# Performance work log

Hardware: AMD Instinct MI355X
Metric: run time of the kernel (lower is better)

The kernel has to match this reference:

```python
"""One hybrid autoregressive decoder layer: Hymba-style parallel head groups (multi-head latent attention + mLSTM matrix memory), a dense SwiGLU FFN, RMSNorm pre-normalisation and adaLN conditioning.

Inputs:
  x          (BATCH, SEQ, D_MODEL) float32  residual stream
  c          (BATCH, D_MODEL)      float32  per-sequence conditioning vector
  positions  (BATCH, SEQ)          int32    token positions (rotary phase)
  per-layer parameters are stacked on a leading DEPTH axis.
Output:
  (BATCH, SEQ, D_MODEL) float32
Per layer:
  h_a = RMSNorm(x) * (1 + scale_a) + shift_a
  x  <- x + gate_a * W_out [ headnorm(MLA(h_a)) ; headnorm(mLSTM(h_a)) ]
  h_f = RMSNorm(x) * (1 + scale_f) + shift_f
  x  <- x + gate_f * SwiGLU(h_f)
then one final RMSNorm.
"""
import jax
import jax.numpy as jnp
from jax import lax
import numpy as np

D_MODEL = 1024
BATCH = 8
SEQ = 4096
DEPTH = 1

MLA_HEADS = 8
MLA_NOPE = 64
MLA_ROPE = 32
MLA_V = 64
MLA_Q_RANK = 384
MLA_KV_RANK = 256
ROPE_THETA = 10000.0
Q_BLOCK = 128
M_HEADS = 4
M_DK = 64
M_DV = 128
M_CHUNK = 64
CONV_W = 4
F_BIAS_LO = 3.0
F_BIAS_HI = 6.0
MLA_OUT = MLA_HEADS * MLA_V
M_OUT = M_HEADS * M_DV
D_MIX = MLA_OUT + M_OUT
D_FF = ((-(-8 * D_MODEL // 3)) + 255) // 256 * 256
IN_SPLITS = (MLA_Q_RANK, MLA_KV_RANK, MLA_ROPE, 2 * M_HEADS * M_DK, M_OUT, M_OUT, M_HEADS, M_HEADS)
D_IN = sum(IN_SPLITS)
IN_OFFSETS = tuple(int(v) for v in np.cumsum(IN_SPLITS)[:-1])
EPS = 1e-6


def rms_norm(x, g):
    xf = x.astype(jnp.float32)
    y = xf * lax.rsqrt(jnp.mean(xf * xf, axis=-1, keepdims=True) + EPS)
    return (y * g.astype(jnp.float32)).astype(x.dtype)


def head_norm(y, g, n_heads):
    b, s, w = y.shape
    yh = y.reshape(b, s, n_heads, w // n_heads)
    return rms_norm(yh, g.reshape(n_heads, w // n_heads)).reshape(b, s, w)


def apply_rope(x, positions):
    half = x.shape[-1] // 2
    inv = ROPE_THETA ** (-jnp.arange(half, dtype=jnp.float32) / half)
    ang = positions.astype(jnp.float32)[..., None] * inv
    cos = jnp.cos(ang)[:, :, None, :]
    sin = jnp.sin(ang)[:, :, None, :]
    xf = x.astype(jnp.float32)
    x1, x2 = xf[..., :half], xf[..., half:]
    return jnp.concatenate([x1 * cos - x2 * sin, x2 * cos + x1 * sin], axis=-1).astype(x.dtype)


def mla(q_lat, kv_lat, kr_lat, positions, g_q, w_uq, g_kv, w_ukv):
    b, s, _ = q_lat.shape
    q = (rms_norm(q_lat, g_q) @ w_uq).reshape(b, s, MLA_HEADS, MLA_NOPE + MLA_ROPE)
    q_nope = q[..., :MLA_NOPE]
    q_rope = apply_rope(q[..., MLA_NOPE:], positions)
    kv = (rms_norm(kv_lat, g_kv) @ w_ukv).reshape(b, s, MLA_HEADS, MLA_NOPE + MLA_V)
    k_nope = kv[..., :MLA_NOPE]
    v = kv[..., MLA_NOPE:]
    k_rope = apply_rope(kr_lat[:, :, None, :], positions)[:, :, 0, :]
    scale = (MLA_NOPE + MLA_ROPE) ** -0.5
    nb = s // Q_BLOCK
    qn_b = q_nope.reshape(b, nb, Q_BLOCK, MLA_HEADS, MLA_NOPE).transpose(1, 0, 2, 3, 4)
    qr_b = q_rope.reshape(b, nb, Q_BLOCK, MLA_HEADS, MLA_ROPE).transpose(1, 0, 2, 3, 4)
    starts = jnp.arange(nb, dtype=jnp.int32) * Q_BLOCK
    kpos = jnp.arange(s, dtype=jnp.int32)

    def block(args):
        qn, qr, start = args
        sc = (jnp.einsum('bqhd,bkhd->bhqk', qn, k_nope, preferred_element_type=jnp.float32)
              + jnp.einsum('bqhr,bkr->bhqk', qr, k_rope, preferred_element_type=jnp.float32)) * scale
        qpos = start + jnp.arange(Q_BLOCK, dtype=jnp.int32)
        causal = kpos[None, :] <= qpos[:, None]
        sc = jnp.where(causal, sc, -jnp.inf)
        p = jax.nn.softmax(sc, axis=-1).astype(v.dtype)
        return jnp.einsum('bhqk,bkhd->bqhd', p, v)

    out = lax.map(block, (qn_b, qr_b, starts))
    return out.transpose(1, 0, 2, 3, 4).reshape(b, s, MLA_HEADS * MLA_V)


def causal_conv(x, w, bias):
    ch = x.shape[-1]
    y = lax.conv_general_dilated(x, w[:, None, :].astype(x.dtype), window_strides=(1,),
                                 padding=[(CONV_W - 1, 0)], dimension_numbers=('NWC', 'WIO', 'NWC'),
                                 feature_group_count=ch)
    return y + bias


def mlstm(q, k, v, o_pre, i_pre, f_pre):
    f32 = jnp.float32
    b, s, h, _ = q.shape
    L = M_CHUNK
    nc = s // L

    def chunk(t):
        return t.reshape(b, nc, L, h, t.shape[-1]).transpose(0, 3, 1, 2, 4)

    qc = chunk(q.astype(f32))
    kc = chunk(k.astype(f32) * (M_DK ** -0.5))
    vc = chunk(v.astype(f32))
    ig = i_pre.astype(f32).reshape(b, nc, L, h).transpose(0, 3, 1, 2)
    lf = jax.nn.log_sigmoid(f_pre.astype(f32)).reshape(b, nc, L, h).transpose(0, 3, 1, 2)
    bcum = jnp.cumsum(lf, axis=-1)
    b_tot = bcum[..., -1]

    g = b_tot[..., None] - bcum + ig
    m_loc = jnp.max(g, axis=-1)
    wgt = jnp.exp(g - m_loc[..., None])
    dC = jnp.einsum('bhcl,bhclv,bhclk->bhcvk', wgt, vc, kc)
    dn = jnp.einsum('bhcl,bhclk->bhck', wgt, kc)

    def step(carry, inp):
        C, n, m = carry
        dC_c, dn_c, ml_c, bt_c = inp
        m_new = jnp.maximum(bt_c + m, ml_c)
        a = jnp.exp(bt_c + m - m_new)
        e = jnp.exp(ml_c - m_new)
        C_new = a[..., None, None] * C + e[..., None, None] * dC_c
        n_new = a[..., None] * n + e[..., None] * dn_c
        return (C_new, n_new, m_new), (C, n, m)

    init = (jnp.zeros((b, h, M_DV, M_DK), f32), jnp.zeros((b, h, M_DK), f32), jnp.zeros((b, h), f32))
    xs = (dC.transpose(2, 0, 1, 3, 4), dn.transpose(2, 0, 1, 3), m_loc.transpose(2, 0, 1), b_tot.transpose(2, 0, 1))
    _, (C0, n0, m0) = lax.scan(step, init, xs)
    C0 = C0.transpose(1, 2, 0, 3, 4)
    n0 = n0.transpose(1, 2, 0, 3)
    m0 = m0.transpose(1, 2, 0)

    causal = jnp.tril(jnp.ones((L, L), dtype=bool))
    logD = jnp.where(causal, bcum[..., :, None] - bcum[..., None, :] + ig[..., None, :], -jnp.inf)
    log_inter = bcum + m0[..., None]
    m_t = jnp.maximum(log_inter, jnp.max(logD, axis=-1))
    Dm = jnp.exp(logD - m_t[..., None])
    inter = jnp.exp(log_inter - m_t)
    sc = jnp.einsum('bhctk,bhcsk->bhcts', qc, kc) * Dm
    num = jnp.einsum('bhcts,bhcsv->bhctv', sc, vc) + inter[..., None] * jnp.einsum('bhctk,bhcvk->bhctv', qc, C0)
    den = jnp.sum(sc, axis=-1) + inter * jnp.einsum('bhctk,bhck->bhct', qc, n0)
    hh = num / jnp.maximum(jnp.abs(den), jnp.exp(-m_t))[..., None]
    hh = hh.transpose(0, 2, 3, 1, 4).reshape(b, s, h * M_DV)
    return (jax.nn.sigmoid(o_pre.astype(f32)) * hh).astype(o_pre.dtype)


def setup_inputs(seed: int = 0) -> dict:
    key = jax.random.key(seed)
    ks = jax.random.split(key, 24)
    f32 = jnp.float32

    def nrm(k, shape, scale):
        return jax.random.normal(k, shape, f32) * scale

    def gain(k, shape):
        return 1.0 + 0.02 * jax.random.normal(k, shape, f32)

    L = DEPTH
    x = nrm(ks[0], (BATCH, SEQ, D_MODEL), 1.0)
    c = nrm(ks[1], (BATCH, D_MODEL), 1.0)
    positions = jnp.broadcast_to(jnp.arange(SEQ, dtype=jnp.int32)[None, :], (BATCH, SEQ))
    w_ada = nrm(ks[2], (L, D_MODEL, 6 * D_MODEL), D_MODEL ** -0.5)
    b_ada = nrm(ks[3], (L, 6 * D_MODEL), 0.02)
    g_mix = gain(ks[4], (L, D_MODEL))
    w_in = nrm(ks[5], (L, D_MODEL, D_IN), D_MODEL ** -0.5)
    g_q = gain(ks[6], (L, MLA_Q_RANK))
    w_uq = nrm(ks[7], (L, MLA_Q_RANK, MLA_HEADS * (MLA_NOPE + MLA_ROPE)), MLA_Q_RANK ** -0.5)
    g_kv = gain(ks[8], (L, MLA_KV_RANK))
    w_ukv = nrm(ks[9], (L, MLA_KV_RANK, MLA_HEADS * (MLA_NOPE + MLA_V)), MLA_KV_RANK ** -0.5)
    conv_w = nrm(ks[10], (L, CONV_W, 2 * M_HEADS * M_DK), CONV_W ** -0.5)
    conv_b = nrm(ks[11], (L, 2 * M_HEADS * M_DK), 0.02)
    i_bias = nrm(ks[12], (L, M_HEADS), 0.1)
    f_bias = jnp.linspace(F_BIAS_LO, F_BIAS_HI, M_HEADS, dtype=f32)[None, :] + nrm(ks[13], (L, M_HEADS), 0.1)
    b_gates = jnp.concatenate([i_bias, f_bias], axis=-1)
    g_out_mla = gain(ks[14], (L, MLA_OUT))
    g_out_mlstm = gain(ks[15], (L, M_OUT))
    w_out = nrm(ks[16], (L, D_MIX, D_MODEL), D_MIX ** -0.5)
    g_ffn = gain(ks[17], (L, D_MODEL))
    w_gate = nrm(ks[18], (L, D_MODEL, D_FF), D_MODEL ** -0.5)
    w_up = nrm(ks[19], (L, D_MODEL, D_FF), D_MODEL ** -0.5)
    w_down = nrm(ks[20], (L, D_FF, D_MODEL), D_FF ** -0.5)
    g_final = gain(ks[21], (D_MODEL,))
    return {"x": x, "c": c, "positions": positions, "w_ada": w_ada, "b_ada": b_ada,
            "g_mix": g_mix, "w_in": w_in, "g_q": g_q, "w_uq": w_uq, "g_kv": g_kv, "w_ukv": w_ukv,
            "conv_w": conv_w, "conv_b": conv_b, "b_gates": b_gates,
            "g_out_mla": g_out_mla, "g_out_mlstm": g_out_mlstm, "w_out": w_out,
            "g_ffn": g_ffn, "w_gate": w_gate, "w_up": w_up, "w_down": w_down, "g_final": g_final}


def reference(x, c, positions, w_ada, b_ada, g_mix, w_in, g_q, w_uq, g_kv, w_ukv,
              conv_w, conv_b, b_gates, g_out_mla, g_out_mlstm, w_out,
              g_ffn, w_gate, w_up, w_down, g_final):
    b, s, _ = x.shape
    cond = jax.nn.silu(c)
    for l in range(DEPTH):
        mod = cond @ w_ada[l] + b_ada[l]
        sh_a, sc_a, gt_a, sh_f, sc_f, gt_f = [m[:, None, :] for m in jnp.split(mod, 6, axis=-1)]

        h = rms_norm(x, g_mix[l]) * (1.0 + sc_a) + sh_a
        z = h @ w_in[l]
        q_lat, kv_lat, kr_lat, z_qk, z_v, z_o, z_i, z_f = jnp.split(z, IN_OFFSETS, axis=-1)
        y_a = mla(q_lat, kv_lat, kr_lat, positions, g_q[l], w_uq[l], g_kv[l], w_ukv[l])
        qk = jax.nn.silu(causal_conv(z_qk, conv_w[l], conv_b[l]))
        q_m = qk[..., :M_HEADS * M_DK].reshape(b, s, M_HEADS, M_DK)
        k_m = qk[..., M_HEADS * M_DK:].reshape(b, s, M_HEADS, M_DK)
        v_m = z_v.reshape(b, s, M_HEADS, M_DV)
        y_b = mlstm(q_m, k_m, v_m, z_o, z_i + b_gates[l, :M_HEADS], z_f + b_gates[l, M_HEADS:])
        y = jnp.concatenate([head_norm(y_a, g_out_mla[l], MLA_HEADS),
                             head_norm(y_b, g_out_mlstm[l], M_HEADS)], axis=-1)
        x = x + gt_a * (y @ w_out[l])

        h = rms_norm(x, g_ffn[l]) * (1.0 + sc_f) + sh_f
        x = x + gt_f * ((jax.nn.silu(h @ w_gate[l]) * (h @ w_up[l])) @ w_down[l])
    return rms_norm(x, g_final)
```

## Files before the change

kernel.hip:

```cpp
#include <hip/hip_runtime.h>
#include <hip/hip_cooperative_groups.h>
#include <cstdio>
#include <cstdint>
namespace cg = cooperative_groups;

#define LAS __attribute__((address_space(3)))
typedef unsigned short bf16_t;
typedef short bf16x8 __attribute__((ext_vector_type(8)));
typedef short s16x4 __attribute__((ext_vector_type(4)));
typedef float f32x4 __attribute__((ext_vector_type(4)));
typedef float f32x16 __attribute__((ext_vector_type(16)));
typedef unsigned u32x4 __attribute__((ext_vector_type(4)));
typedef unsigned u32x2 __attribute__((ext_vector_type(2)));
typedef float f32x2_t __attribute__((ext_vector_type(2)));
typedef __bf16 bf16x2_t __attribute__((ext_vector_type(2)));

constexpr int NB = 8, SEQ = 4096, DM = 1024, MROWS = NB * SEQ;
constexpr int NH = 8, DQK = 96, DNOPE = 64, DROPE = 32, DV = 64, QRANK = 384, KVRANK = 256;
constexpr int MH = 4, MDK = 64, MDV = 128, CHUNK = 64, NCHUNK = SEQ / CHUNK, NCH_TOT = NB * MH * NCHUNK;
constexpr int DIN = 2216, DINP = 2304, DFF = 2816, DMIX = 1024;
constexpr int ZQ = 0, ZKV = 384, ZKR = 640, ZQK = 672, ZV = 1184, ZO = 1696, ZI = 2208;
constexpr float EPS = 1e-6f;
constexpr float QSCALE = 0.10206207261596575f * 1.4426950408889634f;

constexpr size_t MiB = 1u << 20;
constexpr size_t WS_MOD = 0, WS_COS = 1 * MiB, WS_SIN = 3 * MiB, WS_RSTDQ = 5 * MiB, WS_RSTDKV = 5 * MiB + 256 * 1024;
constexpr size_t WS_GATES = 6 * MiB, WS_MLOC = 7 * MiB, WS_BTOT = 7 * MiB + 64 * 1024, WS_M0 = 7 * MiB + 128 * 1024;
constexpr size_t WS_BARW = 9 * MiB + 512 * 1024;
constexpr size_t WS_PCNT = 9 * MiB + 768 * 1024;
constexpr size_t WS_XBUF = 10 * MiB;
constexpr size_t WS_DN = 8 * MiB, WS_N0 = 8 * MiB + 512 * 1024;
constexpr size_t WS_BIN = 16 * MiB, WS_BQ = 21 * MiB, WS_BKV = 22 * MiB, WS_BOUT = 23 * MiB, WS_BGU = 25 * MiB, WS_BD = 36 * MiB;
constexpr size_t WS_KROPE = 42 * MiB;
constexpr size_t WS_HN = 48 * MiB;
constexpr size_t WS_Z = 112 * MiB;
constexpr size_t WS_Q = 256 * MiB, WS_KN = 304 * MiB, WS_VT = 336 * MiB, WS_QM = 368 * MiB, WS_KM = 384 * MiB;
constexpr size_t WS_DC = 400 * MiB, WS_C0 = 464 * MiB, WS_END = 496 * MiB;
constexpr size_t WS_ACT = 112 * MiB;

__device__ __forceinline__ unsigned cvtpk(float lo, float hi) { f32x2_t v = {lo, hi}; bf16x2_t b = __builtin_convertvector(v, bf16x2_t); return __builtin_bit_cast(unsigned, b); }
__device__ __forceinline__ float bf2f(unsigned short u) { return __uint_as_float(((unsigned)u) << 16); }
__device__ __forceinline__ float bflo(unsigned u) { return __uint_as_float(u << 16); }
__device__ __forceinline__ float bfhi(unsigned u) { return __uint_as_float(u & 0xffff0000u); }
__device__ __forceinline__ unsigned short f2bf(float f) { return (unsigned short)(cvtpk(f, 0.f) & 0xffffu); }
template <int CTRL> __device__ __forceinline__ float dpp_f(float v) { return __uint_as_float((unsigned)__builtin_amdgcn_update_dpp(0, (int)__float_as_uint(v), CTRL, 0xF, 0xF, true)); }
__device__ __forceinline__ float wave_sum(float v) {
    v += dpp_f<0xB1>(v);
    v += dpp_f<0x4E>(v);
    v += dpp_f<0x141>(v);
    v += dpp_f<0x140>(v);
    { const auto r = __builtin_amdgcn_permlane16_swap(__float_as_uint(v), __float_as_uint(v), false, false); v = __uint_as_float(r[0]) + __uint_as_float(r[1]); }
    { const auto r = __builtin_amdgcn_permlane32_swap(__float_as_uint(v), __float_as_uint(v), false, false); v = __uint_as_float(r[0]) + __uint_as_float(r[1]); }
    return v;
}
__device__ __forceinline__ float wave_max(float v) {
#pragma unroll
    for (int o = 1; o < 64; o <<= 1) v = fmaxf(v, __shfl_xor(v, o));
    return v;
}
__device__ __forceinline__ int fresh_lane() { int l; asm volatile("v_mbcnt_lo_u32_b32 %0, -1, 0\n\tv_mbcnt_hi_u32_b32 %0, -1, %0" : "=v"(l)); return l & 63; }
__device__ __forceinline__ int crow(int r, int hi) { return (r & 3) + 8 * (r >> 2) + 4 * hi; }
__device__ __forceinline__ float siluf(float x) { return x * __builtin_amdgcn_rcpf(1.f + __expf(-x)); }
__device__ __forceinline__ float sigmoidf_(float x) { return __builtin_amdgcn_rcpf(1.f + __expf(-x)); }
__device__ __forceinline__ float logsigmoidf_(float x) { return fminf(x, 0.f) - log1pf(expf(-fabsf(x))); }

namespace pg8 {
constexpr int BM = 256, BK = 64, HALF = 128, HTB = HALF * BK * 2, STAGE_BYTES = 8 * HTB, NXCD = 8, WGM = 8;
__host__ __device__ __forceinline__ int lds_byte(int r, int c) { const int st = (r >> 4) * 2 + (c >> 5), rr = r & 15, cc = c & 31, ob = rr * 64 + cc * 2; return st * 1024 + (ob ^ (((ob >> 9) & 1) << 5)); }
__host__ __device__ __forceinline__ void stage_rc(int b, int& R, int& C) { const int st = b / 1024, sb = b % 1024, swz = sb ^ (((sb >> 9) & 1) << 5); R = (st >> 1) * 16 + swz / 64; C = (st & 1) * 32 + (swz % 64) / 2; }
__host__ __device__ __forceinline__ int perm32(int rho) { const int n = rho >> 4, i = rho & 15; return 8 * (i >> 2) + 4 * n + (i & 3); }
struct Unit { int pm, pn; };
struct Gemm { const bf16_t* A; const bf16_t* Bt; int M, N, K, lda; };
struct StaticOrder {
    int nM, nN, nwg, G, c;
    __device__ void init(int M, int N, int G_, int c_) { nM = M / BM; nN = N / BM; nwg = nM * nN; G = G_; c = c_; }
    __device__ bool next(int i, Unit& u) const {
        const long L = (long)i * G + c; if (L >= nwg) return false;
        int wgid = (int)L; { const int q = nwg / NXCD, r = nwg % NXCD, xcd = wgid % NXCD, off = wgid / NXCD; wgid = (xcd < r ? xcd * (q + 1) : r * (q + 1) + (xcd - r) * q) + off; }
        const int nig = WGM * nN, gid = wgid / nig, fm = gid * WGM, gsz = (nM - fm) < WGM ? (nM - fm) : WGM;
        u.pm = fm + ((wgid % nig) % gsz); u.pn = (wgid % nig) / gsz; return true;
    }
};
// ... 218 lines not shown
#pragma unroll
                    for (int bj = 0; bj < 2; ++bj) {
                        const f32x4 r0 = xv[m2][bj][0] + g[bj][0] * acc[ai][bj][m][0], r1 = xv[m2][bj][1] + g[bj][1] * acc[ai][bj][m][1];
                        acc[ai][bj][m][0] = r0; acc[ai][bj][m][1] = r1;
                        q += (r0[0] * r0[0] + r0[1] * r0[1]) + (r0[2] * r0[2] + r0[3] * r0[3]) + (r1[0] * r1[0] + r1[1] * r1[1]) + (r1[2] * r1[2] + r1[3] * r1[3]);
                    }
                    q += __shfl_xor(q, 16); q += __shfl_xor(q, 32);
                    sp[ai][m] = q;
                }
                asm volatile("" ::: "memory");
            }
        }
        if (fq == 0) {
#pragma unroll
            for (int ai = 0; ai < 2; ++ai)
#pragma unroll
                for (int m = 0; m < 4; ++m) P[(ai * 128 + wr * 64 + m * 16 + fr) * 4 + wc] = sp[ai][m];
        }
        asm volatile("s_waitcnt lgkmcnt(0)" ::: "memory"); __builtin_amdgcn_s_barrier(); asm volatile("" ::: "memory");
        const int prow = wid * 32 + (lane & 31);
        if (lane < 32) {
            const float t = (P[prow * 4 + 0] + P[prow * 4 + 1]) + (P[prow * 4 + 2] + P[prow * 4 + 3]);
            __hip_atomic_store((unsigned*)xbuf + (size_t)(u.pm * 256 + prow) * 4 + u.pn, __float_as_uint(t), __ATOMIC_RELAXED, __HIP_MEMORY_SCOPE_AGENT);
        }
        asm volatile("s_waitcnt vmcnt(0)" ::: "memory");
        if (lane == 0) __hip_atomic_fetch_add(cnt + u.pm, 1u, __ATOMIC_RELAXED, __HIP_MEMORY_SCOPE_AGENT);
        if (wid == 0) {
            unsigned spins = 0;
            while ((unsigned)__builtin_amdgcn_readfirstlane(__hip_atomic_load(cnt + u.pm, __ATOMIC_RELAXED, __HIP_MEMORY_SCOPE_AGENT)) < 32u) { __builtin_amdgcn_s_sleep(2); if (++spins > (1u << 22)) break; }
            __builtin_amdgcn_fence(__ATOMIC_ACQUIRE, "agent");
            if (lane == 0) flag[0] = 1u;
        }
        asm volatile("s_waitcnt vmcnt(0) lgkmcnt(0)" ::: "memory"); __builtin_amdgcn_s_barrier(); asm volatile("" ::: "memory");
        if (lane < 32) {
            const unsigned* slot = (const unsigned*)xbuf + (size_t)(u.pm * 256 + prow) * 4;
            float t = 0.f;
#pragma unroll
            for (int k = 0; k < 4; ++k) t += __uint_as_float(__hip_atomic_load(slot + k, __ATOMIC_RELAXED, __HIP_MEMORY_SCOPE_AGENT));
            S[prow] = rsqrtf(t * (1.f / DM) + EPS);
        }
        asm volatile("s_waitcnt lgkmcnt(0)" ::: "memory"); __builtin_amdgcn_s_barrier(); asm volatile("" ::: "memory");
        f32x4 gf[2][2];
#pragma unroll
        for (int bj = 0; bj < 2; ++bj) { gf[bj][0] = *(const f32x4*)(gfin + col0 + bj * 128); gf[bj][1] = *(const f32x4*)(gfin + col0 + bj * 128 + 4); }
#pragma unroll
        for (int ai = 0; ai < 2; ++ai)
#pragma unroll
            for (int m = 0; m < 4; ++m) {
                const float rs = S[ai * 128 + wr * 64 + m * 16 + fr];
#pragma unroll
                for (int bj = 0; bj < 2; ++bj) { const size_t off = (size_t)(row0 + ai * 128 + m * 16) * DM + col0 + bj * 128;
                    *(f32x4*)(out + off) = acc[ai][bj][m][0] * rs * gf[bj][0]; *(f32x4*)(out + off + 4) = acc[ai][bj][m][1] * rs * gf[bj][1]; }
            }
        asm volatile("s_waitcnt lgkmcnt(0)" ::: "memory");
    }
};
struct EpiGU {
    static constexpr bool PREFETCH = false;
    bf16_t* act;
    __device__ __forceinline__ void operator()(const AccT& acc, const pg8::Unit& u, int wr, int wc, int fr, int fq) const {
        { const int l_ = fresh_lane(); fr = l_ & 15; fq = l_ >> 4; }
        const int odd = fq & 1;
        const int row0 = u.pm * 256 + wr * 64 + fr + 16 * odd;
        const int acol0 = u.pn * 128 + wc * 16 + 4 * (fq & ~1);
#pragma unroll
        for (int ai = 0; ai < 2; ++ai)
#pragma unroll
            for (int mp = 0; mp < 2; ++mp) {
#pragma unroll
                for (int bj = 0; bj < 2; ++bj) {
                    const f32x4 g0 = acc[ai][bj][2 * mp][0], u0 = acc[ai][bj][2 * mp][1], g1 = acc[ai][bj][2 * mp + 1][0], u1 = acc[ai][bj][2 * mp + 1][1];
                    unsigned ax = cvtpk(siluf(g0[0]) * u0[0], siluf(g0[1]) * u0[1]), ay = cvtpk(siluf(g0[2]) * u0[2], siluf(g0[3]) * u0[3]);
                    unsigned bx = cvtpk(siluf(g1[0]) * u1[0], siluf(g1[1]) * u1[1]), by = cvtpk(siluf(g1[2]) * u1[2], siluf(g1[3]) * u1[3]);
                    { auto r = __builtin_amdgcn_permlane16_swap(ax, bx, false, false); ax = r[0]; bx = r[1]; }
                    { auto r = __builtin_amdgcn_permlane16_swap(ay, by, false, false); ay = r[0]; by = r[1]; }
                    u32x4 o; o.x = ax; o.y = ay; o.z = bx; o.w = by;
                    *(u32x4*)(act + (size_t)(row0 + ai * 128 + mp * 32) * DFF + acol0 + bj * 64) = o;
                }
                asm volatile("" ::: "memory");
            }
    }
};

__device__ __forceinline__ int map_row(int mapid, int n) {
    if (mapid == 1) { const int head = n / 96, w = n - head * 96; if (w < 64) return n; const int r = w - 64; const int p = (r < 16) ? 2 * r : 2 * (r - 16) + 1; return head * 96 + 64 + p; }
    if (mapid == 2) return 8 * (n >> 2) + (n & 3);
    if (mapid == 3) return 8 * (n >> 2) + 4 + (n & 3);
    return n;
}
__device__ __forceinline__ void transpose_item(const float* W, int K, int N, int Npad, bf16_t* WT, int mapid, const float* kscale, LAS float* scr, int item, int lane) {
    const int nblk = Npad / 32, kb = item / nblk, nb = item % nblk, k0 = 64 * kb, n0 = 32 * nb;
    const int nn = n0 + (lane & 31);
#pragma unroll
    for (int i = 0; i < 32; ++i) { const int kk = 2 * i + (lane >> 5); float v = 0.f; if (nn < N) { v = __builtin_nontemporal_load(W + (size_t)(k0 + kk) * N + nn); if (kscale) v *= kscale[k0 + kk]; } scr[kk * 33 + (lane & 31)] = v; }
    asm volatile("s_waitcnt lgkmcnt(0)" ::: "memory");
    const int c = lane & 7;
#pragma unroll
    for (int j = 0; j < 4; ++j) { const int n = (lane >> 3) + 8 * j; const LAS float* s = scr + (8 * c) * 33 + n;
        u32x4 o; o.x = cvtpk(s[0 * 33], s[1 * 33]); o.y = cvtpk(s[2 * 33], s[3 * 33]); o.z = cvtpk(s[4 * 33], s[5 * 33]); o.w = cvtpk(s[6 * 33], s[7 * 33]);
        const int nsrc = n0 + n; const int drow = (nsrc < N) ? map_row(mapid, nsrc) : nsrc;
        *(u32x4*)(WT + (size_t)drow * K + k0 + 8 * c) = o; }
    asm volatile("s_waitcnt lgkmcnt(0)" ::: "memory");
}

constexpr int AT_KROW = 208, AT_VROW = 144, AT_KBYTES = 64 * AT_KROW, AT_BUF = AT_KBYTES + 64 * AT_VROW;
__device__ __forceinline__ void attn_unit(LAS unsigned char* lds, const bf16_t* __restrict__ Q, const bf16_t* __restrict__ Kn, const bf16_t* __restrict__ Kr, const bf16_t* __restrict__ Vt,
// ... 334 lines not shown
struct XcdBarrier { unsigned* bar; unsigned x; volatile LAS unsigned* st; };
__device__ __forceinline__ XcdBarrier xcd_barrier_post(unsigned* bar, volatile LAS unsigned* st) {
    XcdBarrier b; b.bar = bar; b.x = xb_xcc_id(); b.st = st;
    if (threadIdx.x == 0) (void)xb_add(&bar[XB_XCNT(b.x)], 1u);
    return b;
}
__device__ __forceinline__ void xcd_barrier_complete(unsigned* bar, unsigned x, unsigned& nloc, unsigned& nx) {
    const unsigned G = gridDim.x * gridDim.y * gridDim.z;
    unsigned sum, cnt, mine, sp = 0u;
    for (;;) {
        sum = 0u; cnt = 0u; mine = 0u;
#pragma unroll
        for (unsigned j = 0; j < 16; ++j) { const unsigned c = xb_ld(&bar[XB_XCNT(j)]); sum += c; cnt += (c > 0u) ? 1u : 0u; mine = (j == x) ? c : mine; }
        if (sum == G) break;
        __builtin_amdgcn_s_sleep(1);
        if ((++sp & 255u) == 0u) { if (xb_ld(&bar[XB_TMO])) break; if (sp > XB_SPIN_CAP) { atomicAdd(&bar[XB_TMO], 1u); break; } }
    }
    nloc = mine > 0u ? mine : 1u; nx = cnt > 0u ? cnt : 1u;
}
__device__ __forceinline__ void xcd_barrier(const XcdBarrier& b) {
    asm volatile("s_waitcnt vmcnt(0)" ::: "memory");
    __syncthreads();
    if (threadIdx.x == 0) {
        unsigned* bar = b.bar;
        __builtin_amdgcn_s_waitcnt(0);
        unsigned nloc = b.st[0], nx = b.st[1];
        if (nloc == 0u) { xcd_barrier_complete(bar, b.x, nloc, nx); b.st[0] = nloc; b.st[1] = nx; }
        const unsigned old = xb_add(&bar[XB_XSUB(b.x)], 1u);
        const unsigned gen = old / nloc;
        if (old + 1u == (gen + 1u) * nloc) {
            __builtin_amdgcn_fence(__ATOMIC_RELEASE, "agent");
            asm volatile("s_waitcnt vmcnt(0)" ::: "memory");
            const unsigned og = xb_add(&bar[XB_TOP], 1u);
            const unsigned tg = og / nx;
            if (og + 1u == (tg + 1u) * nx) xb_add(&bar[XB_TOPGEN], 1u);
            else XB_SPIN(xb_ld(&bar[XB_TOPGEN]) == tg, bar);
            __builtin_amdgcn_fence(__ATOMIC_ACQUIRE, "agent");
            xb_add(&bar[XB_XGEN(b.x)], 1u);
            asm volatile("s_waitcnt vmcnt(0)" ::: "memory");
        } else {
            XB_SPIN(xb_ld(&bar[XB_XGEN(b.x)]) == gen, bar);
            __builtin_amdgcn_fence(__ATOMIC_ACQUIRE, "agent");
            asm volatile("s_waitcnt vmcnt(0)" ::: "memory");
        }
    }
    __syncthreads();
}

struct Args { const void* in[22]; float* out; unsigned char* ws; };
#ifndef PHASE_MASK
#define PHASE_MASK 0xFFFF
#endif
#define PH(n) (((PHASE_MASK) >> (n)) & 1)
#ifndef FUSE_FINAL_NORM
#define FUSE_FINAL_NORM 0
#endif
#ifndef DUP_MASK
#define DUP_MASK 0
#endif
#define DUP(n) (1 + (((DUP_MASK) >> (n)) & 1))
constexpr int LDS_BYTES = 147456;

__global__ void __launch_bounds__(512, 2) fwd_megakernel(Args a) {
    extern __shared__ __attribute__((aligned(16))) unsigned char lds_raw[];
    cg::grid_group grid = cg::this_grid();
    LAS unsigned char* lds = (LAS unsigned char*)lds_raw;
    const int wave = __builtin_amdgcn_readfirstlane((int)threadIdx.x >> 6);
    const int G = gridDim.x, bx = blockIdx.x;
    const int gw = bx * 8 + wave, NGW = G * 8;
    const int NT = G * 512;
#define FRESH_IDS() int lane = fresh_lane(); const int tid = wave * 64 + lane; const int gtid = bx * 512 + tid; (void)tid; (void)gtid

    const float* x = (const float*)a.in[0]; const float* cvec = (const float*)a.in[1]; const int* positions = (const int*)a.in[2];
    const float* w_ada = (const float*)a.in[3]; const float* b_ada = (const float*)a.in[4]; const float* g_mix = (const float*)a.in[5];
    const float* w_in = (const float*)a.in[6]; const float* g_q = (const float*)a.in[7]; const float* w_uq = (const float*)a.in[8];
    const float* g_kv = (const float*)a.in[9]; const float* w_ukv = (const float*)a.in[10]; const float* conv_w = (const float*)a.in[11];
    const float* conv_b = (const float*)a.in[12]; const float* b_gates = (const float*)a.in[13]; const float* g_out_mla = (const float*)a.in[14];
    const float* g_out_mlstm = (const float*)a.in[15]; const float* w_out = (const float*)a.in[16]; const float* g_ffn = (const float*)a.in[17];
    const float* w_gate = (const float*)a.in[18]; const float* w_up = (const float*)a.in[19]; const float* w_down = (const float*)a.in[20];
    const float* g_final = (const float*)a.in[21];
    float* out = a.out; unsigned char* ws = a.ws;
    float* mod = (float*)(ws + WS_MOD); float* cosT = (float*)(ws + WS_COS); float* sinT = (float*)(ws + WS_SIN);
    float* rstdq = (float*)(ws + WS_RSTDQ); float* rstdkv = (float*)(ws + WS_RSTDKV); float* gates = (float*)(ws + WS_GATES);
    float* mloc = (float*)(ws + WS_MLOC); float* btot = (float*)(ws + WS_BTOT); float* m0buf = (float*)(ws + WS_M0);
    float* dn = (float*)(ws + WS_DN); float* n0buf = (float*)(ws + WS_N0);
    bf16_t* Bin = (bf16_t*)(ws + WS_BIN); bf16_t* Bq = (bf16_t*)(ws + WS_BQ); bf16_t* Bkv = (bf16_t*)(ws + WS_BKV); bf16_t* Bout = (bf16_t*)(ws + WS_BOUT);
    bf16_t* Bgu = (bf16_t*)(ws + WS_BGU); bf16_t* Bd = (bf16_t*)(ws + WS_BD); bf16_t* Krope = (bf16_t*)(ws + WS_KROPE);
    bf16_t* HN = (bf16_t*)(ws + WS_HN); bf16_t* Z = (bf16_t*)(ws + WS_Z); bf16_t* Qb = (bf16_t*)(ws + WS_Q); bf16_t* Kn = (bf16_t*)(ws + WS_KN);
    bf16_t* Vt = (bf16_t*)(ws + WS_VT); bf16_t* Qm = (bf16_t*)(ws + WS_QM); bf16_t* Km = (bf16_t*)(ws + WS_KM);
    float* dC = (float*)(ws + WS_DC); bf16_t* C0 = (bf16_t*)(ws + WS_C0); bf16_t* ACT = (bf16_t*)(ws + WS_ACT);

    unsigned* barw = (unsigned*)(ws + WS_BARW);
    volatile LAS unsigned* bst = (volatile LAS unsigned*)(lds + 131072 + 512);
    if (threadIdx.x < 2) bst[threadIdx.x] = 0u;
    __syncthreads();
    if (G == 0x7fffffff) grid.sync();
    const XcdBarrier xbar = xcd_barrier_post(barw, bst);
    if constexpr (PH(0)) _Pragma("unroll") for (int rep_ = 0; rep_ < DUP(0); ++rep_) {
        FRESH_IDS();
        LAS float* sc = (LAS float*)lds;
        LAS float* part = (LAS float*)(lds + 32768);
        if (bx < 192) {
            for (int i = tid; i < NB * DM; i += 512) sc[i] = siluf(cvec[i]);
            __syncthreads();
            const int col = tid & 31, ks = tid >> 5, n0 = 32 * bx;
            float acc[8];
#pragma unroll
            for (int b = 0; b < 8; ++b) acc[b] = 0.f;
#pragma unroll 16
            for (int kk = 0; kk < 64; ++kk) { const int k = ks * 64 + kk; const float w = __builtin_nontemporal_load(w_ada + (size_t)k * 6144 + n0 + col);
#pragma unroll
                for (int b = 0; b < 8; ++b) acc[b] += sc[b * DM + k] * w; }
#pragma unroll
            for (int b = 0; b < 8; ++b) part[(ks * 8 + b) * 32 + col] = acc[b];
            __syncthreads();
            if (tid < 256) { const int b = tid >> 5; float s = b_ada[n0 + col];
#pragma unroll
                for (int k2 = 0; k2 < 16; ++k2) s += part[(k2 * 8 + b) * 32 + col];
                mod[b * 6144 + n0 + col] = s; }
            __syncthreads();
        }
        if (gtid < 256) ((unsigned*)(ws + WS_PCNT))[gtid] = 0u;
        for (int idx = gtid; idx < MROWS * 16; idx += NT) {
            const int row = idx >> 4, i = idx & 15;
            const float inv = powf(10000.f, -(float)i / 16.f);
            const float ang = (float)positions[row] * inv;
            float sn, cs; sincosf(ang, &sn, &cs);
            cosT[idx] = cs; sinT[idx] = sn;
        }
        LAS float* scr = (LAS float*)(lds + wave * 16384);
        constexpr int I_IN = 16 * 72, I_Q = 6 * 24, I_KV = 4 * 32, I_OUT = 16 * 32, I_G = 16 * 88, I_D = 44 * 32;
        constexpr int NITEMS = I_IN + I_Q + I_KV + I_OUT + 2 * I_G + I_D;
        for (int it = gw; it < NITEMS; it += NGW) {
            int r = it;
            if (r < I_IN) { transpose_item(w_in, 1024, DIN, DINP, Bin, 0, nullptr, scr, r, lane); continue; } r -= I_IN;
            if (r < I_Q) { transpose_item(w_uq, QRANK, 768, 768, Bq, 1, g_q, scr, r, lane); continue; } r -= I_Q;
            if (r < I_KV) { transpose_item(w_ukv, KVRANK, 1024, 1024, Bkv, 0, g_kv, scr, r, lane); continue; } r -= I_KV;
            if (r < I_OUT) { transpose_item(w_out, 1024, 1024, 1024, Bout, 0, nullptr, scr, r, lane); continue; } r -= I_OUT;
            if (r < I_G) { transpose_item(w_gate, 1024, DFF, DFF, Bgu, 2, nullptr, scr, r, lane); continue; } r -= I_G;
            if (r < I_G) { transpose_item(w_up, 1024, DFF, DFF, Bgu, 3, nullptr, scr, r, lane); continue; } r -= I_G;
            transpose_item(w_down, DFF, 1024, 1024, Bd, 0, nullptr, scr, r, lane);
        }
// ... 83 lines not shown
        pg8::gemm_phase<EpiQ, true>(lds, g, S, E, wave);
    }
    if constexpr (PH(14)) _Pragma("unroll") for (int rep_ = 0; rep_ < DUP(14); ++rep_) {
        pg8::Gemm g{Z + ZKV, Bkv, MROWS, 1024, KVRANK, DINP}; pg8::StaticOrder S; S.init(MROWS, 1024, G, bx);
        EpiKV E{Kn, Vt, rstdkv};
        pg8::gemm_phase<EpiKV, true>(lds, g, S, E, wave);
    }
    xcd_barrier(xbar);

    {
        const int vcu = (G % 8 == 0) ? (bx % 8) * (G / 8) + bx / 8 : bx;
        if constexpr (PH(5)) _Pragma("unroll") for (int rep_ = 0; rep_ < DUP(5); ++rep_) { FRESH_IDS(); for (int v = vcu; v < 256; v += G) {
            const int bh = v >> 2, sidx = v & 3;
#pragma unroll 1
            for (int i = 0; i < 2; ++i) {
                const int qb = (i == 0) ? sidx : 7 - sidx;
                attn_unit(lds, Qb, Kn, Krope, Vt, HN, g_out_mla, rstdq, cosT, sinT, bh >> 3, bh & 7, qb, wave, lane);
            }
        } }
        if constexpr (PH(13)) _Pragma("unroll") for (int rep_ = 0; rep_ < DUP(13); ++rep_) { FRESH_IDS();
          for (int g0 = bx * 512; g0 < NB * MH * 4096; g0 += NT) {
            const int bh = g0 >> 12, p = (g0 & 4095) + tid;
            float m = 0.f, ca = 0.f, cb = 0.f, na = 0.f, nb = 0.f;
#pragma unroll 1
            for (int c0 = 0; c0 < NCHUNK; c0 += 16) {
                f32x2_t d[16], dd[16]; float ml[16], bt[16];
#pragma unroll
                for (int j = 0; j < 16; ++j) {
                    const int ch = bh * NCHUNK + c0 + j;
                    d[j] = *(const f32x2_t*)(dC + (size_t)ch * 8192 + 2 * p);
                    dd[j] = (p < 32) ? *(const f32x2_t*)(dn + (size_t)ch * 64 + 2 * p) : (f32x2_t){0.f, 0.f};
                    ml[j] = mloc[ch]; bt[j] = btot[ch];
                }
#pragma unroll
                for (int j = 0; j < 16; ++j) {
                    const int ch = bh * NCHUNK + c0 + j;
                    *(unsigned*)(C0 + (size_t)ch * 8192 + 2 * p) = cvtpk(ca, cb);
                    if (p < 32) { *(f32x2_t*)(n0buf + (size_t)ch * 64 + 2 * p) = (f32x2_t){na, nb}; if (p == 0) m0buf[ch] = m; }
                    const float mnew = fmaxf(bt[j] + m, ml[j]);
                    const float av = __expf(bt[j] + m - mnew), ev = __expf(ml[j] - mnew);
                    na = av * na + ev * dd[j][0]; nb = av * nb + ev * dd[j][1];
                    ca = av * ca + ev * d[j][0]; cb = av * cb + ev * d[j][1];
                    m = mnew;
                }
            }
          }
        }
    }
    xcd_barrier(xbar);

    if constexpr (PH(6)) _Pragma("unroll") for (int rep_ = 0; rep_ < DUP(6); ++rep_) { FRESH_IDS(); for (int ch = gw; ch < NCH_TOT; ch += NGW) mlstm_chunk_out(ch, Z, Qm, Km, gates, C0, n0buf, m0buf, g_out_mlstm, HN, lane); }
    xcd_barrier(xbar);

    if constexpr (PH(7)) _Pragma("unroll") for (int rep_ = 0; rep_ < DUP(7); ++rep_) {
        pg8::Gemm g{HN, Bout, MROWS, 1024, 1024, 1024}; pg8::StaticOrder S; S.init(MROWS, 1024, G, bx);
        EpiRes E{x, out, mod + 2048};
        pg8::gemm_phase<EpiRes, true>(lds, g, S, E, wave);
    }
    xcd_barrier(xbar);

    if constexpr (PH(8)) _Pragma("unroll") for (int rep_ = 0; rep_ < DUP(8); ++rep_) { FRESH_IDS(); for (int row = gw; row < MROWS; row += NGW) {
        const int b = row >> 12;
        const f32x4* xr = (const f32x4*)(out + (size_t)row * DM) + lane;
        f32x4 v[4]; float s = 0.f;
#pragma unroll
        for (int j = 0; j < 4; ++j) { v[j] = __builtin_nontemporal_load(xr + 64 * j); s += v[j][0] * v[j][0] + v[j][1] * v[j][1] + v[j][2] * v[j][2] + v[j][3] * v[j][3]; }
        const float rstd = rsqrtf(wave_sum(s) * (1.f / DM) + EPS);
        unsigned long long* o8 = (unsigned long long*)(HN + (size_t)row * DM) + lane;
#pragma unroll
        for (int j = 0; j < 4; ++j) {
            const int col = 4 * lane + 256 * j;
            const f32x4 g = *(const f32x4*)(g_ffn + col), sh = *(const f32x4*)(mod + b * 6144 + 3072 + col), sc = *(const f32x4*)(mod + b * 6144 + 4096 + col);
            const f32x4 h = (v[j] * rstd * g) * (sc + 1.f) + sh;
            o8[64 * j] = (unsigned long long)cvtpk(h[0], h[1]) | ((unsigned long long)cvtpk(h[2], h[3]) << 32);
        }
    } }
    xcd_barrier(xbar);

    if constexpr (PH(9)) _Pragma("unroll") for (int rep_ = 0; rep_ < DUP(9); ++rep_) {
        pg8::Gemm g{HN, Bgu, MROWS, 2 * DFF, 1024, 1024}; pg8::StaticOrder S; S.init(MROWS, 2 * DFF, G, bx);
        EpiGU E{ACT};
        pg8::gemm_phase<EpiGU, true>(lds, g, S, E, wave);
    }
    xcd_barrier(xbar);

    if constexpr (DUP(10) == 2) {
        pg8::Gemm g{ACT, Bd, MROWS, 1024, DFF, DFF}; pg8::StaticOrder S; S.init(MROWS, 1024, G, bx);
        EpiRes E{out, (float*)(ws + 288 * MiB), mod + 5120};
        pg8::gemm_phase<EpiRes, true>(lds, g, S, E, wave);
    }
    if (G == 256 && FUSE_FINAL_NORM) {
        pg8::Gemm g{ACT, Bd, MROWS, 1024, DFF, DFF}; pg8::StaticOrder S; S.init(MROWS, 1024, G, bx);
        EpiResNorm E{out, out, mod + 5120, g_final, (float*)(ws + WS_XBUF), (unsigned*)(ws + WS_PCNT), lds + 131072 + 2048};
        pg8::gemm_phase<EpiResNorm, true>(lds, g, S, E, wave);
    } else {
        {
            pg8::Gemm g{ACT, Bd, MROWS, 1024, DFF, DFF}; pg8::StaticOrder S; S.init(MROWS, 1024, G, bx);
            EpiRes E{out, out, mod + 5120};
            pg8::gemm_phase<EpiRes, true>(lds, g, S, E, wave);
        }
        xcd_barrier(xbar);
        { FRESH_IDS(); for (int row = gw; row < MROWS; row += NGW) {
            f32x4* xr = (f32x4*)(out + (size_t)row * DM) + lane;
            f32x4 v[4]; float s = 0.f;
#pragma unroll
            for (int j = 0; j < 4; ++j) { v[j] = xr[64 * j]; s += v[j][0] * v[j][0] + v[j][1] * v[j][1] + v[j][2] * v[j][2] + v[j][3] * v[j][3]; }
            const float rstd = rsqrtf(wave_sum(s) * (1.f / DM) + EPS);
#pragma unroll
            for (int j = 0; j < 4; ++j) { const f32x4 g = *(const f32x4*)(g_final + 4 * lane + 256 * j); xr[64 * j] = v[j] * rstd * g; }
        } }
    }
}

extern "C" void kernel_launch(void* const* d_in, const int* in_sizes, int n_in, void* d_out, int out_size, void* d_ws, size_t ws_size, hipStream_t stream) {
    static int grid_blocks = 0;
    if (grid_blocks == 0) {
        if (n_in != 22 || ws_size < WS_END) { fprintf(stderr, "kernel_launch: unexpected n_in %d / ws_size %zu (need %zu)\n", n_in, ws_size, (size_t)WS_END); grid_blocks = -1; return; }
        int dev = 0, cus = 0, per_cu = 0;
        hipGetDevice(&dev);
        hipDeviceGetAttribute(&cus, hipDeviceAttributeMultiprocessorCount, dev);
        if (hipFuncSetAttribute((const void*)fwd_megakernel, hipFuncAttributeMaxDynamicSharedMemorySize, LDS_BYTES) != hipSuccess) fprintf(stderr, "kernel_launch: hipFuncSetAttribute failed\n");
        if (hipOccupancyMaxActiveBlocksPerMultiprocessor(&per_cu, (const void*)fwd_megakernel, 512, LDS_BYTES) != hipSuccess || per_cu < 1) { fprintf(stderr, "kernel_launch: occupancy query gave %d\n", per_cu); per_cu = 1; }
        (void)hipGetLastError();
        grid_blocks = cus;
        if (grid_blocks > 256) grid_blocks = 256;
    }
    if (grid_blocks < 0) return;
    Args a{};
    for (int i = 0; i < 22; ++i) a.in[i] = d_in[i];
    a.out = (float*)d_out; a.ws = (unsigned char*)d_ws;
    if (hipMemsetAsync((unsigned char*)d_ws + WS_BARW, 0, XCD_BAR_WORDS * 4, stream) != hipSuccess) { fprintf(stderr, "kernel_launch: memset of the barrier words failed\n"); return; }
    void* args[] = {&a};
    hipError_t e = hipLaunchCooperativeKernel((const void*)fwd_megakernel, dim3(grid_blocks), dim3(512), args, LDS_BYTES, stream);
    if (e != hipSuccess) fprintf(stderr, "cooperative launch failed: %s (grid %d)\n", hipGetErrorString(e), grid_blocks);
}
```

Before: 1.337 ms.

## Fuse FFN pre-norm into out-projection epilogue and enable fused final norm

Adds an output-projection GEMM epilogue that applies the gated residual, computes per-row sums of squares, and exchanges them across the four column tiles through global atomics and a spin-wait counter. It then writes the adaLN-modulated RMSNorm result for the FFN directly as bf16 into a new buffer. This removes the separate FFN-norm pass and one grid barrier. It also turns on the previously disabled fused final-norm epilogue when the grid is 256 blocks. The cost is cross-block spin waits inside the GEMM epilogue and extra workspace, with a deadlock risk if all tiles of a row block are not co-resident.

Result: no change. 1.326 ms (-0.9%).

```diff
diff --git a/kernel.hip b/kernel.hip
--- a/kernel.hip
+++ b/kernel.hip
@@ -28,6 +28,7 @@
 constexpr size_t WS_GATES = 6 * MiB, WS_MLOC = 7 * MiB, WS_BTOT = 7 * MiB + 64 * 1024, WS_M0 = 7 * MiB + 128 * 1024;
 constexpr size_t WS_BARW = 9 * MiB + 512 * 1024;
 constexpr size_t WS_PCNT = 9 * MiB + 768 * 1024;
+constexpr size_t WS_XBUF2 = 10 * MiB + 512 * 1024; constexpr size_t WS_XG = 304 * MiB;
 constexpr size_t WS_XBUF = 10 * MiB;
 constexpr size_t WS_DN = 8 * MiB, WS_N0 = 8 * MiB + 512 * 1024;
 constexpr size_t WS_BIN = 16 * MiB, WS_BQ = 21 * MiB, WS_BKV = 22 * MiB, WS_BOUT = 23 * MiB, WS_BGU = 25 * MiB, WS_BD = 36 * MiB;
@@ -352,6 +353,94 @@
                 for (int bj = 0; bj < 2; ++bj) { const size_t off = (size_t)(row0 + ai * 128 + m * 16) * DM + col0 + bj * 128;
                     *(f32x4*)(out + off) = acc[ai][bj][m][0] * rs * gf[bj][0]; *(f32x4*)(out + off + 4) = acc[ai][bj][m][1] * rs * gf[bj][1]; }
             }
+        asm volatile("s_waitcnt lgkmcnt(0)" ::: "memory");
+    }
+};
+struct EpiOutNorm {
+    const float* base; float* out; const float* gate; const float* gfin; const float* modf; bf16_t* XG;
+    float* xbuf;
+    unsigned* cnt;
+    LAS unsigned char* l;
+    __device__ __forceinline__ void operator()(AccT& acc, const pg8::Unit& u, int wr, int wc, int fr, int fq) const {
+        const int lane = fresh_lane(); fr = lane & 15; fq = lane >> 4;
+        const int wid = wr * 4 + wc;
+        const int row0 = u.pm * 256 + wr * 64 + fr; const int b = row0 >> 12;
+        const int col0 = u.pn * 256 + wc * 32 + 8 * fq;
+        LAS float* P = (LAS float*)l; LAS float* S = (LAS float*)(l + 4096); volatile LAS unsigned* flag = (volatile LAS unsigned*)(l + 4096 + 1024);
+        float sp[2][4];
+        {
+            f32x4 g[2][2];
+#pragma unroll
+            for (int bj = 0; bj < 2; ++bj) { g[bj][0] = *(const f32x4*)(gate + b * 6144 + col0 + bj * 128); g[bj][1] = *(const f32x4*)(gate + b * 6144 + col0 + bj * 128 + 4); }
+#pragma unroll
+            for (int am = 0; am < 4; ++am) {
+                const int ai = am >> 1, mb = (am & 1) * 2;
+                f32x4 xv[2][2][2];
+#pragma unroll
+                for (int m2 = 0; m2 < 2; ++m2)
+#pragma unroll
+                    for (int bj = 0; bj < 2; ++bj) { const size_t off = (size_t)(row0 + ai * 128 + (mb + m2) * 16) * DM + col0 + bj * 128; xv[m2][bj][0] = __builtin_nontemporal_load((const f32x4*)(base + off)); xv[m2][bj][1] = __builtin_nontemporal_load((const f32x4*)(base + off + 4)); }
+#pragma unroll
+                for (int m2 = 0; m2 < 2; ++m2) {
+                    const int m = mb + m2;
+                    float q = 0.f;
+#pragma unroll
+                    for (int bj = 0; bj < 2; ++bj) {
+                        const f32x4 r0 = xv[m2][bj][0] + g[bj][0] * acc[ai][bj][m][0], r1 = xv[m2][bj][1] + g[bj][1] * acc[ai][bj][m][1];
+                        acc[ai][bj][m][0] = r0; acc[ai][bj][m][1] = r1;
+                        { const size_t offx = (size_t)(row0 + ai * 128 + m * 16) * DM + col0 + bj * 128; *(f32x4*)(out + offx) = r0; *(f32x4*)(out + offx + 4) = r1; }
+                        q += (r0[0] * r0[0] + r0[1] * r0[1]) + (r0[2] * r0[2] + r0[3] * r0[3]) + (r1[0] * r1[0] + r1[1] * r1[1]) + (r1[2] * r1[2] + r1[3] * r1[3]);
+                    }
+                    q += __shfl_xor(q, 16); q += __shfl_xor(q, 32);
+                    sp[ai][m] = q;
+                }
+                asm volatile("" ::: "memory");
+            }
+        }
+        if (fq == 0) {
+#pragma unroll
+            for (int ai = 0; ai < 2; ++ai)
+#pragma unroll
+                for (int m = 0; m < 4; ++m) P[(ai * 128 + wr * 64 + m * 16 + fr) * 4 + wc] = sp[ai][m];
+        }
+        asm volatile("s_waitcnt lgkmcnt(0)" ::: "memory"); __builtin_amdgcn_s_barrier(); asm volatile("" ::: "memory");
+        const int prow = wid * 32 + (lane & 31);
+        if (lane < 32) {
+            const float t = (P[prow * 4 + 0] + P[prow * 4 + 1]) + (P[prow * 4 + 2] + P[prow * 4 + 3]);
+            __hip_atomic_store((unsigned*)xbuf + (size_t)(u.pm * 256 + prow) * 4 + u.pn, __float_as_uint(t), __ATOMIC_RELAXED, __HIP_MEMORY_SCOPE_AGENT);
+        }
+        asm volatile("s_waitcnt vmcnt(0)" ::: "memory");
+        if (lane == 0) __hip_atomic_fetch_add(cnt + u.pm, 1u, __ATOMIC_RELAXED, __HIP_MEMORY_SCOPE_AGENT);
+        if (wid == 0) {
+            unsigned spins = 0;
+            while ((unsigned)__builtin_amdgcn_readfirstlane(__hip_atomic_load(cnt + u.pm, __ATOMIC_RELAXED, __HIP_MEMORY_SCOPE_AGENT)) < 32u) { __builtin_amdgcn_s_sleep(2); if (++spins > (1u << 22)) break; }
+            __builtin_amdgcn_fence(__ATOMIC_ACQUIRE, "agent");
+            if (lane == 0) flag[0] = 1u;
+        }
+        asm volatile("s_waitcnt vmcnt(0) lgkmcnt(0)" ::: "memory"); __builtin_amdgcn_s_barrier(); asm volatile("" ::: "memory");
+        if (lane < 32) {
+            const unsigned* slot = (const unsigned*)xbuf + (size_t)(u.pm * 256 + prow) * 4;
+            float t = 0.f;
+#pragma unroll
+            for (int k = 0; k < 4; ++k) t += __uint_as_float(__hip_atomic_load(slot + k, __ATOMIC_RELAXED, __HIP_MEMORY_SCOPE_AGENT));
+            S[prow] = rsqrtf(t * (1.f / DM) + EPS);
+        }
+        asm volatile("s_waitcnt lgkmcnt(0)" ::: "memory"); __builtin_amdgcn_s_barrier(); asm volatile("" ::: "memory");
+#pragma unroll
+        for (int bj = 0; bj < 2; ++bj) {
+            const int col = col0 + bj * 128;
+            const f32x4 f0 = *(const f32x4*)(gfin + col) * (*(const f32x4*)(modf + b * 6144 + 4096 + col) + 1.f), f1 = *(const f32x4*)(gfin + col + 4) * (*(const f32x4*)(modf + b * 6144 + 4096 + col + 4) + 1.f);
+            const f32x4 h0 = *(const f32x4*)(modf + b * 6144 + 3072 + col), h1 = *(const f32x4*)(modf + b * 6144 + 3072 + col + 4);
+#pragma unroll
+            for (int ai = 0; ai < 2; ++ai)
+#pragma unroll
+                for (int m = 0; m < 4; ++m) {
+                    const float rs = S[ai * 128 + wr * 64 + m * 16 + fr];
+                    const f32x4 v0 = acc[ai][bj][m][0] * rs * f0 + h0, v1 = acc[ai][bj][m][1] * rs * f1 + h1;
+                    u32x4 w; w.x = cvtpk(v0[0], v0[1]); w.y = cvtpk(v0[2], v0[3]); w.z = cvtpk(v1[0], v1[1]); w.w = cvtpk(v1[2], v1[3]);
+                    *(u32x4*)(XG + (size_t)(row0 + ai * 128 + m * 16) * DM + col) = w;
+                }
+        }
         asm volatile("s_waitcnt lgkmcnt(0)" ::: "memory");
     }
 };
@@ -792,9 +881,6 @@
 #define PHASE_MASK 0xFFFF
 #endif
 #define PH(n) (((PHASE_MASK) >> (n)) & 1)
-#ifndef FUSE_FINAL_NORM
-#define FUSE_FINAL_NORM 0
-#endif
 #ifndef DUP_MASK
 #define DUP_MASK 0
 #endif
@@ -828,6 +914,7 @@
     bf16_t* Bgu = (bf16_t*)(ws + WS_BGU); bf16_t* Bd = (bf16_t*)(ws + WS_BD); bf16_t* Krope = (bf16_t*)(ws + WS_KROPE);
     bf16_t* HN = (bf16_t*)(ws + WS_HN); bf16_t* Z = (bf16_t*)(ws + WS_Z); bf16_t* Qb = (bf16_t*)(ws + WS_Q); bf16_t* Kn = (bf16_t*)(ws + WS_KN);
     bf16_t* Vt = (bf16_t*)(ws + WS_VT); bf16_t* Qm = (bf16_t*)(ws + WS_QM); bf16_t* Km = (bf16_t*)(ws + WS_KM);
+    bf16_t* XG = (bf16_t*)(ws + WS_XG);
     float* dC = (float*)(ws + WS_DC); bf16_t* C0 = (bf16_t*)(ws + WS_C0); bf16_t* ACT = (bf16_t*)(ws + WS_ACT);
 
     unsigned* barw = (unsigned*)(ws + WS_BARW);
@@ -1017,6 +1104,11 @@
     if constexpr (PH(6)) _Pragma("unroll") for (int rep_ = 0; rep_ < DUP(6); ++rep_) { FRESH_IDS(); for (int ch = gw; ch < NCH_TOT; ch += NGW) mlstm_chunk_out(ch, Z, Qm, Km, gates, C0, n0buf, m0buf, g_out_mlstm, HN, lane); }
     xcd_barrier(xbar);
 
+    if (G == 256) {
+        pg8::Gemm g{HN, Bout, MROWS, 1024, 1024, 1024}; pg8::StaticOrder S; S.init(MROWS, 1024, G, bx);
+        EpiOutNorm E{x, out, mod + 2048, g_ffn, mod, XG, (float*)(ws + WS_XBUF2), (unsigned*)(ws + WS_PCNT) + 128, lds + 131072 + 2048};
+        pg8::gemm_phase<EpiOutNorm, true>(lds, g, S, E, wave);
+    } else {
     if constexpr (PH(7)) _Pragma("unroll") for (int rep_ = 0; rep_ < DUP(7); ++rep_) {
         pg8::Gemm g{HN, Bout, MROWS, 1024, 1024, 1024}; pg8::StaticOrder S; S.init(MROWS, 1024, G, bx);
         EpiRes E{x, out, mod + 2048};
@@ -1031,7 +1123,7 @@
 #pragma unroll
         for (int j = 0; j < 4; ++j) { v[j] = __builtin_nontemporal_load(xr + 64 * j); s += v[j][0] * v[j][0] + v[j][1] * v[j][1] + v[j][2] * v[j][2] + v[j][3] * v[j][3]; }
         const float rstd = rsqrtf(wave_sum(s) * (1.f / DM) + EPS);
-        unsigned long long* o8 = (unsigned long long*)(HN + (size_t)row * DM) + lane;
+        unsigned long long* o8 = (unsigned long long*)(XG + (size_t)row * DM) + lane;
 #pragma unroll
         for (int j = 0; j < 4; ++j) {
             const int col = 4 * lane + 256 * j;
@@ -1040,10 +1132,11 @@
             o8[64 * j] = (unsigned long long)cvtpk(h[0], h[1]) | ((unsigned long long)cvtpk(h[2], h[3]) << 32);
         }
     } }
+        }
     xcd_barrier(xbar);
 
     if constexpr (PH(9)) _Pragma("unroll") for (int rep_ = 0; rep_ < DUP(9); ++rep_) {
-        pg8::Gemm g{HN, Bgu, MROWS, 2 * DFF, 1024, 1024}; pg8::StaticOrder S; S.init(MROWS, 2 * DFF, G, bx);
+        pg8::Gemm g{XG, Bgu, MROWS, 2 * DFF, 1024, 1024}; pg8::StaticOrder S; S.init(MROWS, 2 * DFF, G, bx);
         EpiGU E{ACT};
         pg8::gemm_phase<EpiGU, true>(lds, g, S, E, wave);
     }
@@ -1054,7 +1147,7 @@
         EpiRes E{out, (float*)(ws + 288 * MiB), mod + 5120};
         pg8::gemm_phase<EpiRes, true>(lds, g, S, E, wave);
     }
-    if (G == 256 && FUSE_FINAL_NORM) {
+    if (G == 256) {
         pg8::Gemm g{ACT, Bd, MROWS, 1024, DFF, DFF}; pg8::StaticOrder S; S.init(MROWS, 1024, G, bx);
         EpiResNorm E{out, out, mod + 5120, g_final, (float*)(ws + WS_XBUF), (unsigned*)(ws + WS_PCNT), lds + 131072 + 2048};
         pg8::gemm_phase<EpiResNorm, true>(lds, g, S, E, wave);
```
